# Optimization experiments

Hardware: AMD Instinct MI355X
Metric: run time of the kernel (lower is better)

The kernel has to match this reference:

```python
"""Two layers of a hybrid causal decoder trunk.

Each layer (all sub-layers adaLN-conditioned on c and pre-RMSNormed):
  x += 0.5 * g1 * SwiGLU_1(mod(rmsnorm(x)))                 # macaron half-step FFN
  h  = mod(rmsnorm(x))
  p  = h @ W_in  -> partitioned into [dilated-attn q,k,v | diff-attn q,k,v | conv GLU]
  A  = LongNet dilated sliding-window attention, patterns (128,1),(512,4),(2048,16),
       per-head outputs combined by softmax denominators (QK-norm, T5 bias)
  B  = differential attention, dense causal, 128-query blocks (QK-norm, T5 bias)
  C  = Conformer conv module (GLU -> causal depthwise conv k=31 -> LayerNorm -> swish)
  y  = sum_i sigmoid(h W_g_i) * (branch_i @ W_b_i);  x += g2 * (y @ W_out)
  x += 0.5 * g3 * SwiGLU_2(mod(rmsnorm(x)))                 # macaron half-step FFN
Inputs: x (BATCH, SEQ, D_MODEL), c (BATCH, D_MODEL), stacked per-layer weights.
Output: (BATCH, SEQ, D_MODEL).
"""
import math
import jax, jax.numpy as jnp
from jax import lax

D_MODEL = 1024
BATCH = 4
SEQ = 4096
DEPTH = 2

HEAD_DIM = 64
HA = 8
DIL_PATTERNS = ((128, 1), (512, 4), (2048, 16))
HB = 4
C_CONV = 512
CONV_K = 31
D_FF = 2816
N_BUCKETS = 32
REL_MAX_DIST = 2048
BLK = 128
MIX_W = 512
A_W = HA * HEAD_DIM
B_W = HB * 2 * HEAD_DIM
IN_W = 3 * A_W + 3 * B_W + 2 * C_CONV
N_BRANCH = 3
EPS = 1e-6
NEG = -1e30


def rmsnorm(x, g):
    xf = x.astype(jnp.float32)
    y = xf * lax.rsqrt(jnp.mean(xf * xf, axis=-1, keepdims=True) + EPS)
    return (y * g.astype(jnp.float32)).astype(x.dtype)


def layernorm(x, g, b):
    xf = x.astype(jnp.float32)
    mu = jnp.mean(xf, axis=-1, keepdims=True)
    var = jnp.mean(jnp.square(xf - mu), axis=-1, keepdims=True)
    y = (xf - mu) * lax.rsqrt(var + EPS) * g.astype(jnp.float32) + b.astype(jnp.float32)
    return y.astype(x.dtype)


def modulate(h, shift, scale):
    return h * (1.0 + scale[:, None, :]) + shift[:, None, :]


def swiglu(h, w_up, w_down):
    gate, up = jnp.split(h @ w_up, 2, axis=-1)
    return (jax.nn.silu(gate) * up) @ w_down


def t5_bucket(dist):
    """Causal T5 bucket of a non-negative int32 distance."""
    max_exact = N_BUCKETS // 2
    d = jnp.maximum(dist.astype(jnp.float32), 1.0)
    large = max_exact + (jnp.log(d / max_exact) / math.log(REL_MAX_DIST / max_exact)
                         * (N_BUCKETS - max_exact)).astype(jnp.int32)
    large = jnp.minimum(large, N_BUCKETS - 1)
    return jnp.where(dist < max_exact, dist, large)


def dilated_window_attn(q, k, v, window, dilation, bias_table):
    """Causal dilated sliding window: query t reads t, t-d, ..., t-window.
    Keys are gathered by stride (residue classes mod d), then a banded block
    attention over each subsequence. q,k,v: (B,S,H,hd). Returns o (B,S,H,hd) f32
    and log-denominator lse (B,S,H) f32."""
    b, s, h, hd = q.shape
    steps = window // dilation
    L = s // dilation
    nb = -(-L // BLK)
    Lp = nb * BLK

    def to_sub(t):
        t = t.reshape(b, L, dilation, h, hd).transpose(0, 2, 3, 1, 4)
        t = jnp.pad(t, ((0, 0), (0, 0), (0, 0), (0, Lp - L), (0, 0)))
        return t.reshape(b, dilation, h, nb, BLK, hd)

    def with_prev(t):
        prev = jnp.pad(t[:, :, :, :-1], ((0, 0), (0, 0), (0, 0), (1, 0), (0, 0), (0, 0)))
        return jnp.concatenate([prev, t], axis=-2)

    qs = to_sub(q)
    kw = with_prev(to_sub(k))
    vw = with_prev(to_sub(v))
    logits = jnp.einsum('bdhnqc,bdhnkc->bdhnqk', qs, kw).astype(jnp.float32) / math.sqrt(hd)
    i = jnp.arange(BLK)[:, None]
    j = jnp.arange(2 * BLK)[None, :]
    rel = i + BLK - j
    valid = ((rel >= 0) & (rel <= steps))[None] & ((jnp.arange(nb)[:, None, None] > 0) | (j >= BLK)[None])
    bias = jnp.moveaxis(bias_table[t5_bucket(jnp.maximum(rel, 0) * dilation)], -1, 0)
    logits = jnp.where(valid, logits + bias[:, None].astype(jnp.float32), NEG)
    m = jnp.max(logits, axis=-1, keepdims=True)
    p = jnp.exp(logits - m)
    den = jnp.sum(p, axis=-1, keepdims=True)
    o = jnp.einsum('bdhnqk,bdhnkc->bdhnqc', p.astype(vw.dtype), vw).astype(jnp.float32) / den
    lse = (m + jnp.log(den))[..., 0]
    o = o.reshape(b, dilation, h, Lp, hd)[:, :, :, :L].transpose(0, 3, 1, 2, 4).reshape(b, s, h, hd)
    lse = lse.reshape(b, dilation, h, Lp)[:, :, :, :L].transpose(0, 3, 1, 2).reshape(b, s, h)
    return o, lse


def dilated_mixer(q, k, v, bias_table):
    outs, lses = [], []
    for window, dilation in DIL_PATTERNS:
        o, lse = dilated_window_attn(q, k, v, window, dilation, bias_table)
        outs.append(o)
        lses.append(lse)
    w = jax.nn.softmax(jnp.stack(lses), axis=0)
    o = jnp.sum(w[..., None] * jnp.stack(outs), axis=0)
    return o.astype(q.dtype)


def diff_attention(q, k, v, lam, bias_table):
    """Causal differential attention. q,k: (B,S,HB,2,hd); v: (B,S,HB,2hd)."""
    b, s, h, _, hd = q.shape
    nb = s // BLK
    qb = q.reshape(b, nb, BLK, h, 2, hd).transpose(1, 0, 3, 4, 2, 5)
    kt = k.transpose(0, 2, 3, 1, 4)
    vt = v.transpose(0, 2, 1, 3)
    kpos = jnp.arange(s)
    scale = 1.0 / math.sqrt(hd)

    def block(args):
        n, qblk = args
        qpos = n * BLK + jnp.arange(BLK)
        dist = qpos[:, None] - kpos[None, :]
        logits = jnp.einsum('bhcqd,bhckd->bhcqk', qblk, kt).astype(jnp.float32) * scale
        bias = jnp.moveaxis(bias_table[t5_bucket(jnp.maximum(dist, 0))], -1, 0)
        logits = jnp.where(dist >= 0, logits + bias[None, :, None].astype(jnp.float32), NEG)
        p = jax.nn.softmax(logits, axis=-1)
        a = p[:, :, 0] - lam * p[:, :, 1]
        return jnp.einsum('bhqk,bhkd->bhqd', a.astype(vt.dtype), vt)

    out = lax.map(block, (jnp.arange(nb), qb))
    return out.transpose(1, 0, 3, 2, 4).reshape(b, s, h, 2 * hd)


def conv_module(u, conv_w, conv_b, ln_g, ln_b):
    u1, u2 = jnp.split(u, 2, axis=-1)
    u = u1 * jax.nn.sigmoid(u2)
    y = lax.conv_general_dilated(u, conv_w[:, None, :].astype(u.dtype), window_strides=(1,),
                                 padding=[(CONV_K - 1, 0)],
                                 dimension_numbers=('NWC', 'WIO', 'NWC'),
                                 feature_group_count=u.shape[-1]) + conv_b
    return jax.nn.silu(layernorm(y, ln_g, ln_b))


def token_mixer(h, l, rel_bias, w_in, qk_gain, lambda_vec, subln_g, conv_w, conv_b,
                conv_ln_g, conv_ln_b, w_branch, w_gate, b_gate, w_out):
    b, s, d = h.shape
    proj = h @ w_in
    qa, ka, va, qb, kb, vb, u = jnp.split(
        proj, [A_W, 2 * A_W, 3 * A_W, 3 * A_W + B_W, 3 * A_W + 2 * B_W, 3 * A_W + 3 * B_W], axis=-1)
    qa = rmsnorm(qa.reshape(b, s, HA, HEAD_DIM), qk_gain[0])
    ka = rmsnorm(ka.reshape(b, s, HA, HEAD_DIM), qk_gain[1])
    va = va.reshape(b, s, HA, HEAD_DIM)
    y_a = dilated_mixer(qa, ka, va, rel_bias[:, :HA]).reshape(b, s, A_W)
    lam_init = 0.8 - 0.6 * math.exp(-0.3 * l)
    lv = lambda_vec.astype(jnp.float32)
    lam = jnp.exp(jnp.sum(lv[0] * lv[1])) - jnp.exp(jnp.sum(lv[2] * lv[3])) + lam_init
    qb = rmsnorm(qb.reshape(b, s, HB, 2, HEAD_DIM), qk_gain[2:4])
    kb = rmsnorm(kb.reshape(b, s, HB, 2, HEAD_DIM), qk_gain[4:6])
    vb = vb.reshape(b, s, HB, 2 * HEAD_DIM)
    ob = diff_attention(qb, kb, vb, lam, rel_bias[:, HA:])
    y_b = (rmsnorm(ob, subln_g) * (1.0 - lam_init)).reshape(b, s, B_W)
    y_c = conv_module(u, conv_w, conv_b, conv_ln_g, conv_ln_b)
    ys = jnp.einsum('gbsm,gmd->bsgd', jnp.stack([y_a, y_b, y_c]), w_branch)
    gates = jax.nn.sigmoid(h @ w_gate + b_gate).reshape(b, s, N_BRANCH, d)
    return jnp.sum(gates * ys, axis=2) @ w_out


def setup_inputs(seed: int = 0) -> dict:
    key = jax.random.key(seed)
    ks = jax.random.split(key, 20)

    def nrm(k, shape, scale):
        return jax.random.normal(k, shape, jnp.float32) * scale

    D = D_MODEL
    return {
        "x": nrm(ks[0], (BATCH, SEQ, D), 1.0),
        "c": nrm(ks[1], (BATCH, D), 1.0),
        "rel_bias": nrm(ks[2], (N_BUCKETS, HA + HB), 0.2),
        "w_ada": nrm(ks[3], (DEPTH, D, 9 * D), 0.5 * D ** -0.5),
        "b_ada": nrm(ks[4], (DEPTH, 9 * D), 0.02),
        "norm_g": 1.0 + nrm(ks[5], (DEPTH, 3, D), 0.02),
        "w_ffn_in": nrm(ks[6], (DEPTH, 2, D, 2 * D_FF), D ** -0.5),
        "w_ffn_out": nrm(ks[7], (DEPTH, 2, D_FF, D), D_FF ** -0.5),
        "w_in": nrm(ks[8], (DEPTH, D, IN_W), D ** -0.5),
        "qk_gain": 1.0 + nrm(ks[9], (DEPTH, 6, HEAD_DIM), 0.02),
        "lambda_vec": nrm(ks[10], (DEPTH, 4, HEAD_DIM), 0.1),
        "subln_g": 1.0 + nrm(ks[11], (DEPTH, 2 * HEAD_DIM), 0.02),
        "conv_w": nrm(ks[12], (DEPTH, CONV_K, C_CONV), CONV_K ** -0.5),
        "conv_b": nrm(ks[13], (DEPTH, C_CONV), 0.02),
        "conv_ln_g": 1.0 + nrm(ks[14], (DEPTH, C_CONV), 0.02),
        "conv_ln_b": nrm(ks[15], (DEPTH, C_CONV), 0.02),
        "w_branch": nrm(ks[16], (DEPTH, N_BRANCH, MIX_W, D), MIX_W ** -0.5),
        "w_gate": nrm(ks[17], (DEPTH, D, N_BRANCH * D), D ** -0.5),
        "b_gate": nrm(ks[18], (DEPTH, N_BRANCH * D), 0.02),
        "w_out": nrm(ks[19], (DEPTH, D, D), D ** -0.5),
    }


def reference(x, c, rel_bias, w_ada, b_ada, norm_g, w_ffn_in, w_ffn_out, w_in, qk_gain,
              lambda_vec, subln_g, conv_w, conv_b, conv_ln_g, conv_ln_b, w_branch, w_gate,
              b_gate, w_out):
    b, s, d = x.shape
    for l in range(DEPTH):
        mod = (jnp.einsum('bd,de->be', jax.nn.silu(c), w_ada[l]) + b_ada[l]).reshape(b, 9, d)
        h = modulate(rmsnorm(x, norm_g[l, 0]), mod[:, 0], mod[:, 1])
        x = x + 0.5 * mod[:, 2][:, None] * swiglu(h, w_ffn_in[l, 0], w_ffn_out[l, 0])
        h = modulate(rmsnorm(x, norm_g[l, 1]), mod[:, 3], mod[:, 4])
        y = token_mixer(h, l, rel_bias, w_in[l], qk_gain[l], lambda_vec[l], subln_g[l],
                        conv_w[l], conv_b[l], conv_ln_g[l], conv_ln_b[l], w_branch[l],
                        w_gate[l], b_gate[l], w_out[l])
        x = x + mod[:, 5][:, None] * y
        h = modulate(rmsnorm(x, norm_g[l, 2]), mod[:, 6], mod[:, 7])
        x = x + 0.5 * mod[:, 8][:, None] * swiglu(h, w_ffn_in[l, 1], w_ffn_out[l, 1])
    return x
```

## Files before the change

### kernel.hip

```cpp
#include <hip/hip_runtime.h>
#include <hip/hip_cooperative_groups.h>
#include <cstdint>
#include <cstdio>
namespace cg = cooperative_groups;

#define LAS __attribute__((address_space(3)))
typedef unsigned short bf16_t;
typedef short bf16x8 __attribute__((ext_vector_type(8)));
typedef short s16x4 __attribute__((ext_vector_type(4)));
typedef float f32x2 __attribute__((ext_vector_type(2)));
typedef float f32x4 __attribute__((ext_vector_type(4)));
typedef float f32x16 __attribute__((ext_vector_type(16)));
typedef unsigned u32x2 __attribute__((ext_vector_type(2)));
typedef unsigned u32x4 __attribute__((ext_vector_type(4)));
typedef __bf16 bf16x2_t __attribute__((ext_vector_type(2)));

constexpr int BATCH = 4, SEQ = 4096, DM = 1024, M = BATCH * SEQ, DEPTH = 2;
constexpr int DFF = 2816, NUP = 2 * DFF;
constexpr int PROJ_W = 3584;
constexpr int GATE_W = 3072, Y_W = 1536, NIN = 7168;
constexpr int C_QA = 0, C_KA = 512, C_VA = 1024, C_QB = 1536, C_KB = 2048, C_VB = 2560, C_U = 3072;
constexpr float LOG2E = 1.4426950408889634f;
constexpr float QSCALE = 0.125f * LOG2E;
constexpr float NEGBIG = -1e30f;
// ... 94 lines not shown
    Unit cur, nxt; int ui = 0;
    if (!S.next(0, cur)) return;
    f32x4 acc[2][2][4][2];
#pragma unroll
    for (int a = 0; a < 2; ++a)
#pragma unroll
        for (int b = 0; b < 2; ++b)
#pragma unroll
            for (int m = 0; m < 4; ++m)
#pragma unroll
                for (int n = 0; n < 2; ++n) acc[a][b][m][n] = (f32x4){0.f, 0.f, 0.f, 0.f};
    bf16x8 At[4][2], B0[2][2], B1[2][2];
    const char* cA = (const char*)g.A + (size_t)cur.pm * tstepA + (size_t)cur.z * g.zA * 2; const char* cB = (const char*)g.Bt + (size_t)cur.pn * tstepB + (size_t)cur.z * g.zB * 2;
    PG8_STAGE(PG8_SB(0, 0), cB, voffB); PG8_STAGE(PG8_SB(0, 1), cB + hstepB, voffB); PG8_STAGE(PG8_SA(0, 0), cA, voffA); PG8_STAGE(PG8_SA(0, 1), cA + hstepA, voffA);
    if (wr == 1) PG8_BAR;
    PG8_WAIT_V(2); PG8_BAR;
    PG8_STAGE(PG8_SB(1, 0), cB + kstep, voffB); PG8_STAGE(PG8_SA(1, 0), cA + kstep, voffA); PG8_STAGE(PG8_SB(1, 1), cB + hstepB + kstep, voffB);
    PG8_WAIT_V(6); PG8_BAR;
    for (;;) {
        const bool has_next = S.next(ui + 1, nxt);
        const char* nA = has_next ? (const char*)g.A + (size_t)nxt.pm * tstepA + (size_t)nxt.z * g.zA * 2 : cA; const char* nB = has_next ? (const char*)g.Bt + (size_t)nxt.pn * tstepB + (size_t)nxt.z * g.zB * 2 : cB;
        for (int t = 0; t < nt; t += 2) {
            const bool last = (t == nt - 2);
            const char* a1 = cA + (size_t)(t + 1) * kstep;
            const char* a2 = last ? nA : cA + (size_t)(t + 2) * kstep; const char* b2 = last ? nB : cB + (size_t)(t + 2) * kstep;
            const char* a3 = a2 + kstep; const char* b3 = b2 + kstep;
            PG8_LDB(B0, 0, 0); PG8_LDB(B1, 0, 1); PG8_SCHED; PG8_LDA(At, 0, 0); PG8_STAGE(PG8_SA(1, 1), a1 + hstepA, voffA);
            PG8_WAIT_V(8); PG8_WAIT_L(0); PG8_BAR; PG8_MMA(0, 0, At, B0); PG8_MMA(0, 1, At, B1); PG8_BAR; PG8_SCHED;
            PG8_LDA(At, 0, 1); PG8_STAGE(PG8_SB(0, 0), b2, voffB); PG8_STAGE(PG8_SB(0, 1), b2 + hstepB, voffB); PG8_STAGE(PG8_SA(0, 0), a2, voffA);
            PG8_WAIT_V(8); PG8_WAIT_L(0); PG8_BAR; PG8_MMA(1, 0, At, B0); PG8_MMA(1, 1, At, B1); PG8_BAR; PG8_SCHED;
            PG8_LDB(B0, 1, 0); PG8_LDB(B1, 1, 1); PG8_SCHED; PG8_LDA(At, 1, 0); PG8_STAGE(PG8_SA(0, 1), a2 + hstepA, voffA);
            PG8_WAIT_V(8); PG8_WAIT_L(0); PG8_BAR; PG8_MMA(0, 0, At, B0); PG8_MMA(0, 1, At, B1); PG8_BAR; PG8_SCHED;
            PG8_LDA(At, 1, 1); PG8_STAGE(PG8_SB(1, 0), b3, voffB); PG8_STAGE(PG8_SB(1, 1), b3 + hstepB, voffB); PG8_STAGE(PG8_SA(1, 0), a3, voffA);
            PG8_WAIT_V(8); PG8_WAIT_L(0); PG8_BAR; PG8_MMA(1, 0, At, B0); PG8_MMA(1, 1, At, B1); PG8_BAR; PG8_SCHED;
        }
        if (wr == 0) PG8_BAR;
        E(acc, cur, wr, wc, fr, fq);
        if (!has_next) break;
#pragma unroll
        for (int a = 0; a < 2; ++a)
#pragma unroll
            for (int b = 0; b < 2; ++b)
#pragma unroll
                for (int m = 0; m < 4; ++m)
#pragma unroll
                    for (int n = 0; n < 2; ++n) acc[a][b][m][n] = (f32x4){0.f, 0.f, 0.f, 0.f};
        cur = nxt; cA = nA; cB = nB; ++ui;
        if (wr == 1) PG8_BAR;
    }
    PG8_WAIT_V(0);
    PG8_BAR;
#undef PG8_SA
#undef PG8_SB
#undef PG8_STAGE
#undef PG8_LDA
#undef PG8_LDB
#undef PG8_MMA
#undef PG8_WAIT_V
#undef PG8_WAIT_L
#undef PG8_BAR
#undef PG8_SCHED
}

__device__ __forceinline__ u32x4 pack8(const f32x4 a, const f32x4 b) { u32x4 w; w.x = pk2(a[0], a[1]); w.y = pk2(a[2], a[3]); w.z = pk2(b[0], b[1]); w.w = pk2(b[2], b[3]); return w; }

struct EpiSwiGLU {
    static constexpr bool PERM = true;
    bf16_t* O;
    __device__ __forceinline__ void operator()(const f32x4 (&acc)[2][2][4][2], const Unit& u, int wr, int wc, int fr, int fq) const {
        const int row0 = u.pm * BM + wr * 64 + fr, col0 = u.pn * HALF + wc * 32 + 8 * fq;
#pragma unroll
        for (int ai = 0; ai < 2; ++ai)
#pragma unroll
            for (int m = 0; m < 4; ++m) {
                f32x4 h0, h1;
#pragma unroll
                for (int i = 0; i < 4; ++i) { h0[i] = siluf_(acc[ai][0][m][0][i]) * acc[ai][1][m][0][i]; h1[i] = siluf_(acc[ai][0][m][1][i]) * acc[ai][1][m][1][i]; }
                *(u32x4*)(O + (size_t)(row0 + ai * HALF + m * 16) * DFF + col0) = pack8(h0, h1);
            }
    }
};
struct EpiResidual {
    static constexpr bool PERM = false;
    float* out; const float* gvec; float coef;
    __device__ __forceinline__ void operator()(const f32x4 (&acc)[2][2][4][2], const Unit& u, int wr, int wc, int fr, int fq) const {
        const int row0 = u.pm * BM + wr * 64 + fr, col0 = u.pn * BM + wc * 32 + 4 * fq; const int b = u.pm >> 4;
        f32x4 gv[2][2];
#pragma unroll
        for (int bj = 0; bj < 2; ++bj)
#pragma unroll
            for (int n = 0; n < 2; ++n) gv[bj][n] = *(const f32x4*)(gvec + (size_t)b * 9216 + col0 + bj * HALF + n * 16) * coef;
#pragma unroll
        for (int ai = 0; ai < 2; ++ai)
#pragma unroll
            for (int m = 0; m < 4; ++m) { float* rowp = out + (size_t)(row0 + ai * HALF + m * 16) * DM + col0;
#pragma unroll
                for (int bj = 0; bj < 2; ++bj)
#pragma unroll
                    for (int n = 0; n < 2; ++n) { float* p = rowp + bj * HALF + n * 16; *(f32x4*)p = *(const f32x4*)p + gv[bj][n] * acc[ai][bj][m][n]; } }
    }
};
struct EpiInGate {
    static constexpr bool PERM = true;
    bf16_t* proj; bf16_t* gates; const float* bgate;
    __device__ __forceinline__ void operator()(const f32x4 (&acc)[2][2][4][2], const Unit& u, int wr, int wc, int fr, int fq) const {
        const int row0 = u.pm * BM + wr * 64 + fr; const int cw = wc * 32 + 8 * fq;
        if (u.pn < 12) {
#pragma unroll
            for (int ai = 0; ai < 2; ++ai)
#pragma unroll
                for (int m = 0; m < 4; ++m) { bf16_t* rp = proj + (size_t)(row0 + ai * HALF + m * 16) * PROJ_W + u.pn * BM + cw;
#pragma unroll
                    for (int bj = 0; bj < 2; ++bj) *(u32x4*)(rp + bj * HALF) = pack8(acc[ai][bj][m][0], acc[ai][bj][m][1]); }
        } else if (u.pn < 16) {
#pragma unroll
            for (int ai = 0; ai < 2; ++ai)
#pragma unroll
                for (int m = 0; m < 4; ++m) { f32x4 h0, h1;
#pragma unroll
                    for (int i = 0; i < 4; ++i) { h0[i] = acc[ai][0][m][0][i] * sigmoidf_(acc[ai][1][m][0][i]); h1[i] = acc[ai][0][m][1][i] * sigmoidf_(acc[ai][1][m][1][i]); }
                    *(u32x4*)(proj + (size_t)(row0 + ai * HALF + m * 16) * PROJ_W + C_U + (u.pn - 12) * HALF + cw) = pack8(h0, h1); }
        } else {
            const int cb = (u.pn - 16) * BM + cw;
            f32x4 bv[2][2];
#pragma unroll
            for (int bj = 0; bj < 2; ++bj) { bv[bj][0] = *(const f32x4*)(bgate + cb + bj * HALF); bv[bj][1] = *(const f32x4*)(bgate + cb + bj * HALF + 4); }
#pragma unroll
            for (int ai = 0; ai < 2; ++ai)
#pragma unroll
                for (int m = 0; m < 4; ++m) { bf16_t* rp = gates + (size_t)(row0 + ai * HALF + m * 16) * GATE_W + cb;
#pragma unroll
                    for (int bj = 0; bj < 2; ++bj) { f32x4 h0, h1;
#pragma unroll
                        for (int i = 0; i < 4; ++i) { h0[i] = sigmoidf_(acc[ai][bj][m][0][i] + bv[bj][0][i]); h1[i] = sigmoidf_(acc[ai][bj][m][1][i] + bv[bj][1][i]); }
                        *(u32x4*)(rp + bj * HALF) = pack8(h0, h1); } }
        }
    }
};
struct EpiBranch {
    static constexpr bool PERM = true;
    const bf16_t* gates; float* tmp; bf16_t* merged;
    __device__ __forceinline__ void operator()(const f32x4 (&acc)[2][2][4][2], const Unit& u, int wr, int wc, int fr, int fq) const {
        const int row0 = u.pm * BM + wr * 64 + fr; const int cb = u.pn * BM + wc * 32 + 8 * fq; const int z = u.z;
#pragma unroll
        for (int ai = 0; ai < 2; ++ai)
#pragma unroll
            for (int m = 0; m < 4; ++m) { const size_t row = (size_t)(row0 + ai * HALF + m * 16);
#pragma unroll
                for (int bj = 0; bj < 2; ++bj) {
                    const u32x4 gw = *(const u32x4*)(gates + row * GATE_W + z * 1024 + cb + bj * HALF);
                    f32x4 t0, t1;
                    t0[0] = bf_lo(gw.x) * acc[ai][bj][m][0][0]; t0[1] = bf_hi(gw.x) * acc[ai][bj][m][0][1]; t0[2] = bf_lo(gw.y) * acc[ai][bj][m][0][2]; t0[3] = bf_hi(gw.y) * acc[ai][bj][m][0][3];
                    t1[0] = bf_lo(gw.z) * acc[ai][bj][m][1][0]; t1[1] = bf_hi(gw.z) * acc[ai][bj][m][1][1]; t1[2] = bf_lo(gw.w) * acc[ai][bj][m][1][2]; t1[3] = bf_hi(gw.w) * acc[ai][bj][m][1][3];
                    float* tp = tmp + row * DM + cb + bj * HALF;
                    if (z > 0) { t0 += *(const f32x4*)tp; t1 += *(const f32x4*)(tp + 4); }
                    if (z < 2) { *(f32x4*)tp = t0; *(f32x4*)(tp + 4) = t1; }
                    else *(u32x4*)(merged + row * DM + cb + bj * HALF) = pack8(t0, t1);
                } }
    }
};
}

struct Ctx {
    LAS unsigned char* lds;
    int tid, lane, wave, G, vcu, bx;
    const float* const* in;
    float* out; unsigned char* ws;
};
#define WSP(T, off) ((T*)(C.ws + (off)))
__device__ __forceinline__ Ctx rectx(const Ctx& C0) { Ctx C = C0; int t = threadIdx.x; asm volatile("" : "+v"(t)); C.tid = t; C.lane = t & 63; C.wave = __builtin_amdgcn_readfirstlane(t >> 6);
    int z = 0; asm volatile("" : "+s"(z)); C.G += z; C.bx += z; C.vcu += z; C.ws += z; C.out += z; C.in += z; C.lds += z; return C; }

__device__ __forceinline__ void transpose_item(const float* W, int ldw, int srccol0, int k0, bf16_t* WT, int K, int dstrow0, LAS float* scr, int lane) {
#pragma unroll 8
    for (int i = 0; i < 32; ++i) { const int kk = 2 * i + (lane >> 5); scr[kk * 33 + (lane & 31)] = W[(size_t)(k0 + kk) * ldw + srccol0 + (lane & 31)]; }
    asm volatile("s_waitcnt lgkmcnt(0)" ::: "memory");
    const int c = lane & 7;
#pragma unroll
    for (int j = 0; j < 4; ++j) { const int n = (lane >> 3) + 8 * j; const LAS float* s = scr + (8 * c) * 33 + n;
        u32x4 o; o.x = pk2(s[0 * 33], s[1 * 33]); o.y = pk2(s[2 * 33], s[3 * 33]); o.z = pk2(s[4 * 33], s[5 * 33]); o.w = pk2(s[6 * 33], s[7 * 33]);
        *(u32x4*)(WT + (size_t)(dstrow0 + n) * K + k0 + 8 * c) = o; }
    asm volatile("s_waitcnt lgkmcnt(0)" ::: "memory");
}
__device__ __forceinline__ int up_srccol(int n0) { const int tile = n0 >> 8, half = (n0 >> 7) & 1, j = n0 & 127; return half * DFF + tile * 128 + j; }
__device__ __forceinline__ int win_srccol(int n0) { if (n0 < 3072) return n0; const int t = (n0 - 3072) >> 8, half = ((n0 - 3072) >> 7) & 1, j = n0 & 127; return 3072 + half * 512 + t * 128 + j; }

__device__ __forceinline__ void convert_weights(const Ctx& C0, int l) {
    const Ctx C = rectx(C0);
    LAS float* scr = (LAS float*)(C.lds + C.wave * 16384);
    const int gw = C.vcu * 8 + C.wave, NGW = C.G * 8;
    constexpr int I_UP = (DM / 64) * (NUP / 32), I_DN = (DFF / 64) * (DM / 32), I_INA = (DM / 64) * (4096 / 32), I_INB = (DM / 64) * (3072 / 32), I_BRN = (512 / 64) * (DM / 32), I_OUTN = (DM / 64) * (DM / 32);
    constexpr int NITEMS = 2 * I_UP + 2 * I_DN + I_INA + I_INB + 3 * I_BRN + I_OUTN;
    const float* wffin = C.in[I_WFFIN] + (size_t)l * 2 * DM * NUP;
    const float* wffout = C.in[I_WFFOUT] + (size_t)l * 2 * DFF * DM;
    const float* win = C.in[I_WIN] + (size_t)l * DM * 4096;
    const float* wgate = C.in[I_WGATE] + (size_t)l * DM * 3072;
    const float* wbr = C.in[I_WBR] + (size_t)l * 3 * 512 * DM;
    const float* wout = C.in[I_WOUT] + (size_t)l * DM * DM;
    for (int it = gw; it < NITEMS; it += NGW) {
        int r = it;
        if (r < 2 * I_UP) { const int f = r / I_UP; r -= f * I_UP; const int nblk = NUP / 32, kb = r / nblk, nb = r % nblk;
            transpose_item(wffin + (size_t)f * DM * NUP, NUP, up_srccol(nb * 32), kb * 64, WSP(bf16_t, f ? W_UP1 : W_UP0), DM, nb * 32, scr, C.lane); continue; }
        r -= 2 * I_UP;
        if (r < 2 * I_DN) { const int f = r / I_DN; r -= f * I_DN; const int nblk = DM / 32, kb = r / nblk, nb = r % nblk;
            transpose_item(wffout + (size_t)f * DFF * DM, DM, nb * 32, kb * 64, WSP(bf16_t, f ? W_DN1 : W_DN0), DFF, nb * 32, scr, C.lane); continue; }
        r -= 2 * I_DN;
        if (r < I_INA) { const int nblk = 4096 / 32, kb = r / nblk, nb = r % nblk;
            transpose_item(win, 4096, win_srccol(nb * 32), kb * 64, WSP(bf16_t, W_IN), DM, nb * 32, scr, C.lane); continue; }
        r -= I_INA;
        if (r < I_INB) { const int nblk = 3072 / 32, kb = r / nblk, nb = r % nblk;
            transpose_item(wgate, 3072, nb * 32, kb * 64, WSP(bf16_t, W_IN), DM, 4096 + nb * 32, scr, C.lane); continue; }
        r -= I_INB;
        if (r < 3 * I_BRN) { const int gI = r / I_BRN; r -= gI * I_BRN; const int nblk = DM / 32, kb = r / nblk, nb = r % nblk;
            transpose_item(wbr + (size_t)gI * 512 * DM, DM, nb * 32, kb * 64, WSP(bf16_t, W_BR) + (size_t)gI * DM * 512, 512, nb * 32, scr, C.lane); continue; }
        r -= 3 * I_BRN;
        { const int nblk = DM / 32, kb = r / nblk, nb = r % nblk;
            transpose_item(wout, DM, nb * 32, kb * 64, WSP(bf16_t, W_OUT), DM, nb * 32, scr, C.lane); }
    }
}

__device__ __forceinline__ void prologue_misc(const Ctx& C0) {
    const Ctx C = rectx(C0);
    const int gtid = C.bx * NTHREADS + C.tid, NT = C.G * NTHREADS;
    {
        const f32x4* s = (const f32x4*)C.in[I_X]; f32x4* d = (f32x4*)C.out;
        for (int i = gtid; i < M * DM / 4; i += NT) d[i] = s[i];
    }
    {
        const float* relb = C.in[I_RELB];
        float* ta = WSP(float, WS_TBLA); float* tb = WSP(float, WS_TBLB);
        for (int i = gtid; i < 3 * 8 * 192; i += NT) { const int p = i / (8 * 192), h = (i / 192) % 8, idx = i % 192, rel = idx - 32; const int dil = (p == 0) ? 1 : (p == 1 ? 4 : 16);
            ta[i] = (rel >= 0 && rel <= 128) ? relb[t5_bucket(rel * dil) * 12 + h] * LOG2E : NEGBIG; }
        for (int i = gtid; i < 4 * 4224; i += NT) { const int h = i / 4224, dist = (i % 4224) - 128;
            tb[i] = (dist >= 0) ? relb[t5_bucket(dist) * 12 + 8 + h] * LOG2E : NEGBIG; }
        if (gtid < DEPTH) { const float* lv = C.in[I_LAMV] + gtid * 256; float a = 0.f, b = 0.f;
            for (int i = 0; i < 64; ++i) { a += lv[i] * lv[64 + i]; b += lv[128 + i] * lv[192 + i]; }
            const float lam_init = 0.8f - 0.6f * expf(-0.3f * (float)gtid);
            WSP(float, WS_LAM)[gtid] = expf(a) - expf(b) + lam_init; }
    }
    {
        LAS float* sc = (LAS float*)C.lds;
        LAS float* red = (LAS float*)(C.lds + 16384);
        const float* cin = C.in[I_C];
        for (int i = C.tid; i < 4096; i += NTHREADS) sc[i] = siluf_(cin[i]);
        __syncthreads();
        for (int it = C.bx; it < 2 * 144; it += C.G) {
            const int l = it / 144, cb = it % 144; const int e = cb * 64 + C.lane;
            const float* w = C.in[I_WADA] + (size_t)l * DM * 9216 + e;
            float a0 = 0.f, a1 = 0.f, a2 = 0.f, a3 = 0.f; const int d0 = C.wave * 128;
#pragma unroll 8
            for (int d = 0; d < 128; ++d) { const float wv = w[(size_t)(d0 + d) * 9216]; a0 += sc[d0 + d] * wv; a1 += sc[1024 + d0 + d] * wv; a2 += sc[2048 + d0 + d] * wv; a3 += sc[3072 + d0 + d] * wv; }
            red[(C.wave * 4 + 0) * 64 + C.lane] = a0; red[(C.wave * 4 + 1) * 64 + C.lane] = a1; red[(C.wave * 4 + 2) * 64 + C.lane] = a2; red[(C.wave * 4 + 3) * 64 + C.lane] = a3;
            __syncthreads();
            if (C.tid < 256) { const int b = C.tid >> 6, ln = C.tid & 63; float s = 0.f;
#pragma unroll
                for (int w8 = 0; w8 < 8; ++w8) s += red[(w8 * 4 + b) * 64 + ln];
                const int ee = cb * 64 + ln;
                WSP(float, WS_MOD)[((size_t)l * 4 + b) * 9216 + ee] = s + C.in[I_BADA][l * 9216 + ee]; }
            __syncthreads();
        }
    }
}

__device__ __forceinline__ void norm_phase(const Ctx& C0, int l, int which) {
    const Ctx C = rectx(C0);
    const int gw = C.vcu * 8 + C.wave, NGW = C.G * 8;
    const float* g = C.in[I_NORMG] + ((size_t)l * 3 + which) * DM;
    const float* mod = WSP(float, WS_MOD) + (size_t)l * 4 * 9216;
    bf16_t* H = WSP(bf16_t, WS_H);
    for (int row = gw; row < M; row += NGW) {
        const int b = row >> 12;
        const f32x4* xr = (const f32x4*)(C.out + (size_t)row * DM) + C.lane;
        const f32x4* sh = (const f32x4*)(mod + (size_t)b * 9216 + (3 * which) * 1024) + C.lane;
        const f32x4* scl = (const f32x4*)(mod + (size_t)b * 9216 + (3 * which + 1) * 1024) + C.lane;
        const f32x4* gg = (const f32x4*)g + C.lane;
        f32x4 v[4]; float s = 0.f;
#pragma unroll
        for (int j = 0; j < 4; ++j) { v[j] = xr[64 * j]; s += (v[j].x * v[j].x + v[j].y * v[j].y) + (v[j].z * v[j].z + v[j].w * v[j].w); }
        const float rstd = 1.0f / sqrtf(wave_sum(s, C.lane) * (1.0f / DM) + EPS);
        u32x2* o8 = (u32x2*)(H + (size_t)row * DM) + C.lane;
#pragma unroll
        for (int j = 0; j < 4; ++j) { const f32x4 gv = gg[64 * j], sv = scl[64 * j], hv = sh[64 * j];
            f32x4 y = (v[j] * rstd) * gv; y = y * (sv + 1.0f) + hv;
            u32x2 w; w.x = pk2(y.x, y.y); w.y = pk2(y.z, y.w); o8[64 * j] = w; }
    }
}

__device__ __forceinline__ void qknorm_phase(const Ctx& C0, int l) {
    const Ctx C = rectx(C0);
    const int gw = C.vcu * 8 + C.wave, NGW = C.G * 8;
    const float* qkg = C.in[I_QKG] + (size_t)l * 6 * 64;
    bf16_t* proj = WSP(bf16_t, WS_PROJ);
    const int d0 = (C.lane & 7) * 8, grp = C.lane >> 3;
    for (int row = gw; row < M; row += NGW) {
#pragma unroll
        for (int sec = 0; sec < 4; ++sec) {
            const int cbase = (sec == 0) ? C_QA : (sec == 1) ? C_KA : (sec == 2) ? C_QB : C_KB;
            int gi; float sc;
            if (sec == 0) { gi = 0; sc = QSCALE; } else if (sec == 1) { gi = 1; sc = 1.f; } else if (sec == 2) { gi = 2 + (grp & 1); sc = QSCALE; } else { gi = 4 + (grp & 1); sc = 1.f; }
            u32x4* p = (u32x4*)(proj + (size_t)row * PROJ_W + cbase + C.lane * 8);
            const u32x4 w = *p;
            float x[8] = {bf_lo(w.x), bf_hi(w.x), bf_lo(w.y), bf_hi(w.y), bf_lo(w.z), bf_hi(w.z), bf_lo(w.w), bf_hi(w.w)};
            float s = 0.f;
#pragma unroll
            for (int i = 0; i < 8; ++i) s += x[i] * x[i];
            s += shx(s, 1, C.lane); s += shx(s, 2, C.lane); s += shx(s, 4, C.lane);
            const float r = sc / sqrtf(s * (1.0f / 64.0f) + EPS);
            const f32x4 g0 = *(const f32x4*)(qkg + gi * 64 + d0), g1 = *(const f32x4*)(qkg + gi * 64 + d0 + 4);
            u32x4 o; o.x = pk2(x[0] * r * g0.x, x[1] * r * g0.y); o.y = pk2(x[2] * r * g0.z, x[3] * r * g0.w); o.z = pk2(x[4] * r * g1.x, x[5] * r * g1.y); o.w = pk2(x[6] * r * g1.z, x[7] * r * g1.w);
            *p = o;
        }
    }
}

__device__ __forceinline__ void conv_phase(const Ctx& C0, int l) {
    const Ctx C = rectx(C0);
    const bf16_t* proj = WSP(const bf16_t, WS_PROJ); bf16_t* Y = WSP(bf16_t, WS_Y);
    LAS bf16_t* ut = (LAS bf16_t*)C.lds;
    LAS float* yt = (LAS float*)(C.lds + 65536);
    const int c = C.tid;
    float w[31];
#pragma unroll
    for (int j = 0; j < 31; ++j) w[j] = C.in[I_CONVW][((size_t)l * 31 + j) * 512 + c];
    const float cb = C.in[I_CONVB][l * 512 + c];
    const float* lng = C.in[I_CLNG] + l * 512; const float* lnb = C.in[I_CLNB] + l * 512;
    for (int un = C.vcu; un < M / 32; un += C.G) {
        const int row0 = un * 32, t0 = row0 & (SEQ - 1);
        for (int i = C.tid; i < 62 * 64; i += NTHREADS) { const int rr = i >> 6, ch = i & 63; const int t = t0 - 30 + rr;
            u32x4 v = (u32x4){0u, 0u, 0u, 0u};
            if (t >= 0) v = *(const u32x4*)(proj + (size_t)(row0 - 30 + rr) * PROJ_W + C_U + ch * 8);
            *(LAS u32x4*)(ut + rr * 512 + ch * 8) = v; }
        __syncthreads();
#pragma unroll 1
        for (int g8 = 0; g8 < 4; ++g8) {
            float uu[38];
#pragma unroll
            for (int i = 0; i < 38; ++i) uu[i] = __uint_as_float((unsigned)ut[(g8 * 8 + i) * 512 + c] << 16);
#pragma unroll
            for (int i = 0; i < 8; ++i) { float a = cb;
#pragma unroll
                for (int j = 0; j < 31; ++j) a += w[j] * uu[i + j];
                yt[(g8 * 8 + i) * 512 + c] = a; }
        }
        __syncthreads();
#pragma unroll
        for (int rr = 0; rr < 4; ++rr) { const int r = C.wave * 4 + rr; const LAS float* yr = yt + r * 512 + C.lane * 8;
            float x[8]; float s = 0.f;
#pragma unroll
            for (int i = 0; i < 8; ++i) { x[i] = yr[i]; s += x[i]; }
            const float mean = wave_sum(s, C.lane) * (1.0f / 512.0f); float q = 0.f;
#pragma unroll
            for (int i = 0; i < 8; ++i) { x[i] -= mean; q += x[i] * x[i]; }
            const float rstd = 1.0f / sqrtf(wave_sum(q, C.lane) * (1.0f / 512.0f) + EPS);
            float o[8];
#pragma unroll
// ... 78 lines not shown
                for (int s16 = 0; s16 < 2; ++s16) { const int ksg = 2 * (w + s) + s16; const bf16x8 pf = pfrag(S[s], s16);
#pragma unroll
                    for (int dblk = 0; dblk < 2; ++dblk) { const bf16x8 vf = vfrag(Vl + dblk * 24576 + ksg * 1024 + vlane);
                        o[dblk] = __builtin_amdgcn_mfma_f32_32x32x16_bf16(vf, pf, o[dblk], 0, 0, 0); } }
            }
        }
        const float rden = 1.0f / den;
        bf16_t* Op; int opitch;
        if (p == 0) { Op = WSP(bf16_t, WS_Y); opitch = Y_W; } else { Op = WSP(bf16_t, WS_H) + (size_t)(p - 1) * M * 512; opitch = 512; }
        bf16_t* orow = Op + tq * opitch + h * 64;
#pragma unroll
        for (int dblk = 0; dblk < 2; ++dblk)
#pragma unroll
            for (int rg = 0; rg < 4; ++rg) { u32x2 wv; wv.x = pk2(o[dblk][4 * rg] * rden, o[dblk][4 * rg + 1] * rden); wv.y = pk2(o[dblk][4 * rg + 2] * rden, o[dblk][4 * rg + 3] * rden);
                *(u32x2*)(orow + 32 * dblk + 8 * rg + 4 * hi) = wv; }
        if (hi == 0) WSP(float, WS_LSE)[((size_t)p * M + tq) * 8 + h] = mx + log2f(den);
        __syncthreads();
    }
}

__device__ __forceinline__ void combine_phase(const Ctx& C0) {
    const Ctx C = rectx(C0);
    const int gtid = C.bx * NTHREADS + C.tid, NT = C.G * NTHREADS;
    bf16_t* Y = WSP(bf16_t, WS_Y); const bf16_t* O1 = WSP(const bf16_t, WS_H); const bf16_t* O2 = O1 + (size_t)M * 512; const float* lse = WSP(const float, WS_LSE);
    for (int i = gtid; i < M * 64; i += NT) { const int row = i >> 6, c8 = i & 63, h = c8 >> 3;
        const float l0 = lse[(size_t)row * 8 + h], l1 = lse[((size_t)M + row) * 8 + h], l2 = lse[((size_t)2 * M + row) * 8 + h];
        const float mx = fmaxf(l0, fmaxf(l1, l2)); float w0 = fast_exp2(l0 - mx), w1 = fast_exp2(l1 - mx), w2 = fast_exp2(l2 - mx); const float rs = 1.0f / (w0 + w1 + w2); w0 *= rs; w1 *= rs; w2 *= rs;
        u32x4* yp = (u32x4*)(Y + (size_t)row * Y_W + c8 * 8);
        const u32x4 a = *yp, b = *(const u32x4*)(O1 + (size_t)row * 512 + c8 * 8), c = *(const u32x4*)(O2 + (size_t)row * 512 + c8 * 8);
        u32x4 o;
        o.x = pk2(w0 * bf_lo(a.x) + w1 * bf_lo(b.x) + w2 * bf_lo(c.x), w0 * bf_hi(a.x) + w1 * bf_hi(b.x) + w2 * bf_hi(c.x));
        o.y = pk2(w0 * bf_lo(a.y) + w1 * bf_lo(b.y) + w2 * bf_lo(c.y), w0 * bf_hi(a.y) + w1 * bf_hi(b.y) + w2 * bf_hi(c.y));
        o.z = pk2(w0 * bf_lo(a.z) + w1 * bf_lo(b.z) + w2 * bf_lo(c.z), w0 * bf_hi(a.z) + w1 * bf_hi(b.z) + w2 * bf_hi(c.z));
        o.w = pk2(w0 * bf_lo(a.w) + w1 * bf_lo(b.w) + w2 * bf_lo(c.w), w0 * bf_hi(a.w) + w1 * bf_hi(b.w) + w2 * bf_hi(c.w));
        *yp = o; }
}

__device__ __forceinline__ void diff_unit(const Ctx& C, int l, int b, int h, int qb) {
    const bf16_t* proj = WSP(const bf16_t, WS_PROJ);
    LAS float* tbl = (LAS float*)(C.lds + 65536);
    const int lane = C.lane, r32 = lane & 31, hi = lane >> 5, w = C.wave, comp = w >> 2, wq = w & 3;
    const int vlane = ((lane >> 4) & 1) * 32 + (lane & 3) * 8 + (4 * hi + ((lane & 15) >> 2)) * 64;
    const size_t tokbase = (size_t)b * SEQ; const int q0 = qb * 128;
    const int nkt = 2 * (qb + 1);
    for (int i = C.tid; i < 4224; i += NTHREADS) tbl[i] = WSP(const float, WS_TBLB)[h * 4224 + i];
    u32x4 kreg[2], vreg[2];
#define DIFF_LOAD(kt) do { _Pragma("unroll") for (int i_ = 0; i_ < 2; ++i_) { const int idx = C.tid + 512 * i_; \
        { const int cp = idx >> 9, chunk = (idx & 511) >> 6, key = idx & 63; kreg[i_] = *(const u32x4*)(proj + (tokbase + (size_t)(kt) * 64 + key) * PROJ_W + C_KB + h * 128 + cp * 64 + chunk * 8); } \
        { const int dblk = idx >> 8, ks = (idx & 255) >> 6, k16 = (idx & 63) >> 2, c4 = idx & 3; vreg[i_] = *(const u32x4*)(proj + (tokbase + (size_t)(kt) * 64 + ks * 16 + k16) * PROJ_W + C_VB + h * 128 + dblk * 32 + c4 * 8); } } } while (0)
#define DIFF_STORE(buf) do { _Pragma("unroll") for (int i_ = 0; i_ < 2; ++i_) { const int idx = C.tid + 512 * i_; \
        *(LAS u32x4*)(C.lds + (buf) * 32768 + idx * 16) = kreg[i_]; *(LAS u32x4*)(C.lds + (buf) * 32768 + 16384 + idx * 16) = vreg[i_]; } } while (0)
    DIFF_LOAD(0);
    const int qrow = q0 + 32 * wq + r32;
    bf16x8 qf[4];
#pragma unroll
    for (int d0 = 0; d0 < 4; ++d0) qf[d0] = *(const bf16x8*)(proj + (tokbase + qrow) * PROJ_W + C_QB + h * 128 + comp * 64 + d0 * 16 + hi * 8);
    DIFF_STORE(0);
    __syncthreads();
    f32x16 o[4]; o[0] = (f32x16){}; o[1] = (f32x16){}; o[2] = (f32x16){}; o[3] = (f32x16){};
    float mrun = NEGBIG, lrun = 0.f;
#pragma unroll 1
    for (int kt = 0; kt < nkt; ++kt) {
        const int buf = kt & 1;
        if (kt + 1 < nkt) DIFF_LOAD(kt + 1);
        const LAS unsigned char* Kc = C.lds + buf * 32768 + comp * 8192;
        const LAS unsigned char* Vc = C.lds + buf * 32768 + 16384;
        f32x16 S0, S1;
        {
            const LAS float* tb1 = tbl + (qrow - 64 * kt + 128 - 4 * hi - 27 - 32);
#pragma unroll
            for (int rg = 0; rg < 16; ++rg) { S0[rg] = tb1[32 + 27 - ((rg & 3) + 8 * (rg >> 2))]; S1[rg] = tb1[27 - ((rg & 3) + 8 * (rg >> 2))]; }
#pragma unroll
            for (int d0 = 0; d0 < 4; ++d0) {
                const bf16x8 k0 = *(const LAS bf16x8*)(Kc + (2 * d0 + hi) * 1024 + r32 * 16);
                const bf16x8 k1 = *(const LAS bf16x8*)(Kc + (2 * d0 + hi) * 1024 + (32 + r32) * 16);
                S0 = __builtin_amdgcn_mfma_f32_32x32x16_bf16(k0, qf[d0], S0, 0, 0, 0);
                S1 = __builtin_amdgcn_mfma_f32_32x32x16_bf16(k1, qf[d0], S1, 0, 0, 0);
            }
        }
        float mx = NEGBIG;
#pragma unroll
        for (int rg = 0; rg < 16; ++rg) mx = fmaxf(mx, fmaxf(S0[rg], S1[rg]));
        mx = fmaxf(mx, shx(mx, 32, C.lane));
        const float mnew = fmaxf(mrun, mx);
        if (__any(mnew > mrun)) {
            const float alpha = fast_exp2(mrun - mnew);
            lrun *= alpha;
#pragma unroll
            for (int d = 0; d < 4; ++d)
#pragma unroll
                for (int rg = 0; rg < 16; ++rg) o[d][rg] *= alpha;
            mrun = mnew;
        }
        float ps = 0.f;
#pragma unroll
        for (int rg = 0; rg < 16; ++rg) { S0[rg] = fast_exp2(S0[rg] - mrun); S1[rg] = fast_exp2(S1[rg] - mrun); ps += S0[rg] + S1[rg]; }
        lrun += ps;
#pragma unroll
        for (int kk = 0; kk < 2; ++kk)
#pragma unroll
            for (int s16 = 0; s16 < 2; ++s16) { const int ksg = 2 * kk + s16; const bf16x8 pf = pfrag(kk ? S1 : S0, s16);
#pragma unroll
                for (int dblk = 0; dblk < 4; ++dblk) { const bf16x8 vf = vfrag(Vc + dblk * 4096 + ksg * 1024 + vlane);
                    o[dblk] = __builtin_amdgcn_mfma_f32_32x32x16_bf16(vf, pf, o[dblk], 0, 0, 0); } }
        if (kt + 1 < nkt) DIFF_STORE(buf ^ 1);
        __syncthreads();
    }
#undef DIFF_LOAD
#undef DIFF_STORE
    lrun += shx(lrun, 32, C.lane);
    const float rl = 1.0f / lrun;
    const float lam = WSP(const float, WS_LAM)[l];
    const float lam_init = 0.8f - 0.6f * expf(-0.3f * (float)l);
    LAS float* ex = (LAS float*)(C.lds + wq * 16384);
    if (comp == 1) {
#pragma unroll
        for (int dblk = 0; dblk < 4; ++dblk)
#pragma unroll
            for (int rg = 0; rg < 16; ++rg) ex[(32 * dblk + crow(rg, hi)) * 32 + r32] = o[dblk][rg] * rl * lam;
    }
    __syncthreads();
    if (comp == 0) {
        float ss = 0.f;
#pragma unroll
        for (int dblk = 0; dblk < 4; ++dblk)
#pragma unroll
            for (int rg = 0; rg < 16; ++rg) { const float v = o[dblk][rg] * rl - ex[(32 * dblk + crow(rg, hi)) * 32 + r32]; o[dblk][rg] = v; ss += v * v; }
        ss += shx(ss, 32, C.lane);
        const float rs = (1.0f - lam_init) / sqrtf(ss * (1.0f / 128.0f) + EPS);
        const float* sg = C.in[I_SUBLN] + l * 128;
        bf16_t* yrow = WSP(bf16_t, WS_Y) + (tokbase + qrow) * Y_W + 512 + h * 128;
#pragma unroll
        for (int dblk = 0; dblk < 4; ++dblk)
#pragma unroll
            for (int rg = 0; rg < 4; ++rg) { const int d = 32 * dblk + 8 * rg + 4 * hi; const f32x4 g = *(const f32x4*)(sg + d);
                u32x2 wv; wv.x = pk2(o[dblk][4 * rg] * rs * g.x, o[dblk][4 * rg + 1] * rs * g.y); wv.y = pk2(o[dblk][4 * rg + 2] * rs * g.z, o[dblk][4 * rg + 3] * rs * g.w);
                *(u32x2*)(yrow + d) = wv; }
    }
    __syncthreads();
}
__device__ __forceinline__ void diff_phase(const Ctx& C0, int l) {
    const Ctx C = rectx(C0);
    for (int pi = C.vcu; pi < 256; pi += C.G) {
        const int bh = pi >> 4, j = pi & 15;
        diff_unit(C, l, bh >> 2, bh & 3, 31 - j);
        diff_unit(C, l, bh >> 2, bh & 3, j);
    }
}


#define XB_TMO      128
#define XB_XCNT(j)  (256  + 64 * (j))
#define XB_XSUB(j)  (1280 + 64 * (j))
#define XB_XGEN(j)  (2304 + 64 * (j))
#define XB_TOP      3328
#define XB_TOPGEN   3392
#define XCD_BAR_WORDS 3456
#define XB_SPIN_CAP (1u << 18)
__device__ __forceinline__ unsigned xb_ld(unsigned* p)              { return __hip_atomic_load(p, __ATOMIC_RELAXED, __HIP_MEMORY_SCOPE_AGENT); }
__device__ __forceinline__ unsigned xb_add(unsigned* p, unsigned v) { return __hip_atomic_fetch_add(p, v, __ATOMIC_RELAXED, __HIP_MEMORY_SCOPE_AGENT); }
__device__ __forceinline__ unsigned xb_xcc_id() { return (unsigned)__builtin_amdgcn_s_getreg((3 << 11) | 20) & 0xFu; }
#define XB_SPIN(cond, bar) do { unsigned _sp = 0; while (cond) { __builtin_amdgcn_s_sleep(1); \
    if ((++_sp & 255u) == 0u) { if (xb_ld(&(bar)[XB_TMO])) break; if (_sp > XB_SPIN_CAP) { atomicAdd(&(bar)[XB_TMO], 1u); break; } } } } while (0)
struct XcdBarrier { unsigned* bar; unsigned x; volatile LAS unsigned* st; };
__device__ __forceinline__ XcdBarrier xcd_barrier_post(unsigned* bar, volatile LAS unsigned* st) {
    XcdBarrier b; b.bar = bar; b.x = xb_xcc_id(); b.st = st;
    if (threadIdx.x == 0) (void)xb_add(&bar[XB_XCNT(b.x)], 1u);
    return b;
}
__device__ __forceinline__ void xcd_barrier_complete(unsigned* bar, unsigned x, unsigned& nloc, unsigned& nx) {
    const unsigned G = gridDim.x * gridDim.y * gridDim.z;
    unsigned sum, cnt, mine, sp = 0u;
    for (;;) {
        sum = 0u; cnt = 0u; mine = 0u;
#pragma unroll
        for (unsigned j = 0; j < 16; ++j) { const unsigned c = xb_ld(&bar[XB_XCNT(j)]); sum += c; cnt += (c > 0u) ? 1u : 0u; mine = (j == x) ? c : mine; }
        if (sum == G) break;
        __builtin_amdgcn_s_sleep(1);
        if ((++sp & 255u) == 0u) { if (xb_ld(&bar[XB_TMO])) break; if (sp > XB_SPIN_CAP) { atomicAdd(&bar[XB_TMO], 1u); break; } }
    }
    nloc = mine > 0u ? mine : 1u; nx = cnt > 0u ? cnt : 1u;
}
__device__ __forceinline__ void xcd_barrier(const XcdBarrier& b) {
    asm volatile("s_waitcnt vmcnt(0)" ::: "memory");
    __syncthreads();
    if (threadIdx.x == 0) {
        unsigned* bar = b.bar;
        __builtin_amdgcn_s_waitcnt(0);
        unsigned nloc = b.st[0], nx = b.st[1];
        if (nloc == 0u) { xcd_barrier_complete(bar, b.x, nloc, nx); b.st[0] = nloc; b.st[1] = nx; }
        const unsigned old = xb_add(&bar[XB_XSUB(b.x)], 1u);
        const unsigned gen = old / nloc;
        if (old + 1u == (gen + 1u) * nloc) {
            __builtin_amdgcn_fence(__ATOMIC_RELEASE, "agent");
            asm volatile("s_waitcnt vmcnt(0)" ::: "memory");
            const unsigned og = xb_add(&bar[XB_TOP], 1u);
            const unsigned tg = og / nx;
            if (og + 1u == (tg + 1u) * nx) xb_add(&bar[XB_TOPGEN], 1u);
            else XB_SPIN(xb_ld(&bar[XB_TOPGEN]) == tg, bar);
            __builtin_amdgcn_fence(__ATOMIC_ACQUIRE, "agent");
            xb_add(&bar[XB_XGEN(b.x)], 1u);
            asm volatile("s_waitcnt vmcnt(0)" ::: "memory");
        } else {
            XB_SPIN(xb_ld(&bar[XB_XGEN(b.x)]) == gen, bar);
            __builtin_amdgcn_fence(__ATOMIC_ACQUIRE, "agent");
            asm volatile("s_waitcnt vmcnt(0)" ::: "memory");
        }
    }
    __syncthreads();
}
constexpr int LDS_BARST = 131072 + 512;

__global__ void __launch_bounds__(NTHREADS, 2) fwd_megakernel(Params P) {
    extern __shared__ __attribute__((aligned(16))) unsigned char lds_raw[];
    cg::grid_group grid = cg::this_grid();
    Ctx CB;
    CB.lds = (LAS unsigned char*)lds_raw;
    CB.tid = 0; CB.lane = 0; CB.wave = 0;
    CB.G = gridDim.x; CB.bx = blockIdx.x; CB.vcu = (CB.G % 8 == 0) ? (CB.bx % 8) * (CB.G / 8) + CB.bx / 8 : CB.bx;
    CB.in = P.in; CB.out = P.out; CB.ws = P.ws;

    unsigned* barw = (unsigned*)(P.ws + WS_CTL);
    if (blockIdx.x == 0) for (int i = threadIdx.x; i < XCD_BAR_WORDS; i += NTHREADS) __hip_atomic_store(barw + i, 0u, __ATOMIC_RELAXED, __HIP_MEMORY_SCOPE_AGENT);
    volatile LAS unsigned* barst = (volatile LAS unsigned*)(CB.lds + LDS_BARST);
    if (threadIdx.x < 2) barst[threadIdx.x] = 0u;
    __syncthreads();
    XcdBarrier xbar; xbar.bar = barw; xbar.x = 0; xbar.st = barst;
    constexpr int NSTEP = 14;
#pragma unroll 1
    for (int step = 0; step < DEPTH * NSTEP; ++step) {
        const int l = step / NSTEP, s = step - l * NSTEP;
        const Ctx C = rectx(CB);
        const float* modl = WSP(const float, WS_MOD) + (size_t)l * 4 * 9216;
        switch (s) {
        case 0: if (l == 0) prologue_misc(C); convert_weights(C, l); break;
        case 1: norm_phase(C, l, 0); break;
        case 4: norm_phase(C, l, 1); break;
        case 11: norm_phase(C, l, 2); break;
        case 2: case 12: {
            const int f = (s == 12);
            pg8::Gemm g{WSP(const bf16_t, WS_H), WSP(const bf16_t, f ? W_UP1 : W_UP0), DM, DM, DM, 0, 0};
            pg8::TileOrder S; S.init(M, NUP, C.G, C.bx, 1);
            pg8::EpiSwiGLU E{WSP(bf16_t, WS_PROJ)};
            pg8::gemm_phase(C.lds, g, S, E);
        } break;
        case 3: case 13: {
            const int f = (s == 13);
            pg8::Gemm g{WSP(const bf16_t, WS_PROJ), WSP(const bf16_t, f ? W_DN1 : W_DN0), DFF, DFF, DFF, 0, 0};
            pg8::TileOrder S; S.init(M, DM, C.G, C.bx, 1);
            pg8::EpiResidual E{C.out, modl + (f ? 8 : 2) * 1024, 0.5f};
            pg8::gemm_phase(C.lds, g, S, E);
        } break;
        case 5: {
            pg8::Gemm g{WSP(const bf16_t, WS_H), WSP(const bf16_t, W_IN), DM, DM, DM, 0, 0};
            pg8::TileOrder S; S.init(M, NIN, C.G, C.bx, 1);
            pg8::EpiInGate E{WSP(bf16_t, WS_PROJ), WSP(bf16_t, WS_GATES), C.in[I_BGATE] + (size_t)l * GATE_W};
            pg8::gemm_phase(C.lds, g, S, E);
        } break;
        case 6: qknorm_phase(C, l); conv_phase(C, l); break;
        case 7: dilated_phase(C); break;
        case 8: combine_phase(C); diff_phase(C, l); break;
        case 9: {
            pg8::Gemm g{WSP(const bf16_t, WS_Y), WSP(const bf16_t, W_BR), Y_W, 512, 512, 512, (long)DM * 512};
            pg8::TileOrder S; S.init(M, DM, C.G, C.bx, 3);
            pg8::EpiBranch E{WSP(const bf16_t, WS_GATES), WSP(float, WS_PROJ), WSP(bf16_t, WS_H)};
            pg8::gemm_phase(C.lds, g, S, E);
        } break;
        case 10: {
            pg8::Gemm g{WSP(const bf16_t, WS_H), WSP(const bf16_t, W_OUT), DM, DM, DM, 0, 0};
            pg8::TileOrder S; S.init(M, DM, C.G, C.bx, 1);
            pg8::EpiResidual E{C.out, modl + 5 * 1024, 1.0f};
            pg8::gemm_phase(C.lds, g, S, E);
        } break;
        default: break;
        }
        if (step == 0) { grid.sync(); xbar = xcd_barrier_post(barw, barst); }
        else if (step + 1 < DEPTH * NSTEP) xcd_barrier(xbar);
    }
}

extern "C" void kernel_launch(void* const* d_in, const int* in_sizes, int n_in, void* d_out, int out_size, void* d_ws, size_t ws_size, hipStream_t stream) {
    static int grid = 0;
    if (grid == 0) {
        int dev = 0, cus = 0, per_cu = 0;
        if (n_in != 20 || out_size != M * DM || ws_size < WS_END) { fprintf(stderr, "kernel_launch: unexpected problem shape (n_in %d out %d ws %zu)\n", n_in, out_size, ws_size); grid = -1; return; }
        hipGetDevice(&dev);
        hipDeviceGetAttribute(&cus, hipDeviceAttributeMultiprocessorCount, dev);
        hipFuncSetAttribute((const void*)fwd_megakernel, hipFuncAttributeMaxDynamicSharedMemorySize, LDS_BYTES);
        hipOccupancyMaxActiveBlocksPerMultiprocessor(&per_cu, (const void*)fwd_megakernel, NTHREADS, LDS_BYTES);
        (void)hipGetLastError();
        if (per_cu < 1) { fprintf(stderr, "kernel_launch: occupancy query says %d blocks per CU\n", per_cu); per_cu = 1; }
        grid = cus;
    }
    if (grid < 0) return;
    Params p{};
    for (int i = 0; i < 20; ++i) p.in[i] = (const float*)d_in[i];
    p.out = (float*)d_out; p.ws = (unsigned char*)d_ws; p.dbg = 0; p.pad = 0;
    void* args[] = {&p};
    hipError_t e = hipLaunchCooperativeKernel((const void*)fwd_megakernel, dim3(grid), dim3(NTHREADS), args, LDS_BYTES, stream);
    if (e != hipSuccess) fprintf(stderr, "cooperative launch failed: %s (grid %d)\n", hipGetErrorString(e), grid);
}
```

Measured before the change: 2.800 ms.

## Drop input copy, keep branch partials in bf16, lazy softmax rescale, add probe

Removes the prologue copy of x into the output and has the first norm and the first residual epilogue read from the input directly. The three-branch accumulation now keeps partial sums in bf16 inside the merged buffer instead of an fp32 temp, which halves that traffic but rounds the partials to bf16. The diff-attention online softmax only rescales when the running max rises by more than 8 (log2 units), skipping most rescales at the cost of exposure to larger exponents. It also adds a compile-time PROBE_STEP hook that repeats one step for timing, disabled by default.

```diff
diff --git a/kernel.hip b/kernel.hip
--- a/kernel.hip
+++ b/kernel.hip
@@ -200,7 +200,7 @@
 };
 struct EpiResidual {
     static constexpr bool PERM = false;
-    float* out; const float* gvec; float coef;
+    const float* src; float* out; const float* gvec; float coef;
     __device__ __forceinline__ void operator()(const f32x4 (&acc)[2][2][4][2], const Unit& u, int wr, int wc, int fr, int fq) const {
         const int row0 = u.pm * BM + wr * 64 + fr, col0 = u.pn * BM + wc * 32 + 4 * fq; const int b = u.pm >> 4;
         f32x4 gv[2][2];
@@ -211,11 +211,11 @@
 #pragma unroll
         for (int ai = 0; ai < 2; ++ai)
 #pragma unroll
-            for (int m = 0; m < 4; ++m) { float* rowp = out + (size_t)(row0 + ai * HALF + m * 16) * DM + col0;
+            for (int m = 0; m < 4; ++m) { float* rowp = out + (size_t)(row0 + ai * HALF + m * 16) * DM + col0; const float* srow = src + (size_t)(row0 + ai * HALF + m * 16) * DM + col0;
 #pragma unroll
                 for (int bj = 0; bj < 2; ++bj)
 #pragma unroll
-                    for (int n = 0; n < 2; ++n) { float* p = rowp + bj * HALF + n * 16; *(f32x4*)p = *(const f32x4*)p + gv[bj][n] * acc[ai][bj][m][n]; } }
+                    for (int n = 0; n < 2; ++n) { float* p = rowp + bj * HALF + n * 16; *(f32x4*)p = *(const f32x4*)(srow + bj * HALF + n * 16) + gv[bj][n] * acc[ai][bj][m][n]; } }
     }
 };
 struct EpiInGate {
@@ -257,7 +257,7 @@
 };
 struct EpiBranch {
     static constexpr bool PERM = true;
-    const bf16_t* gates; float* tmp; bf16_t* merged;
+    const bf16_t* gates; bf16_t* merged;
     __device__ __forceinline__ void operator()(const f32x4 (&acc)[2][2][4][2], const Unit& u, int wr, int wc, int fr, int fq) const {
         const int row0 = u.pm * BM + wr * 64 + fr; const int cb = u.pn * BM + wc * 32 + 8 * fq; const int z = u.z;
 #pragma unroll
@@ -267,13 +267,13 @@
 #pragma unroll
                 for (int bj = 0; bj < 2; ++bj) {
                     const u32x4 gw = *(const u32x4*)(gates + row * GATE_W + z * 1024 + cb + bj * HALF);
+                    u32x4* mp = (u32x4*)(merged + row * DM + cb + bj * HALF);
                     f32x4 t0, t1;
                     t0[0] = bf_lo(gw.x) * acc[ai][bj][m][0][0]; t0[1] = bf_hi(gw.x) * acc[ai][bj][m][0][1]; t0[2] = bf_lo(gw.y) * acc[ai][bj][m][0][2]; t0[3] = bf_hi(gw.y) * acc[ai][bj][m][0][3];
                     t1[0] = bf_lo(gw.z) * acc[ai][bj][m][1][0]; t1[1] = bf_hi(gw.z) * acc[ai][bj][m][1][1]; t1[2] = bf_lo(gw.w) * acc[ai][bj][m][1][2]; t1[3] = bf_hi(gw.w) * acc[ai][bj][m][1][3];
-                    float* tp = tmp + row * DM + cb + bj * HALF;
-                    if (z > 0) { t0 += *(const f32x4*)tp; t1 += *(const f32x4*)(tp + 4); }
-                    if (z < 2) { *(f32x4*)tp = t0; *(f32x4*)(tp + 4) = t1; }
-                    else *(u32x4*)(merged + row * DM + cb + bj * HALF) = pack8(t0, t1);
+                    if (z > 0) { const u32x4 pv = *mp;
+                        t0[0] += bf_lo(pv.x); t0[1] += bf_hi(pv.x); t0[2] += bf_lo(pv.y); t0[3] += bf_hi(pv.y); t1[0] += bf_lo(pv.z); t1[1] += bf_hi(pv.z); t1[2] += bf_lo(pv.w); t1[3] += bf_hi(pv.w); }
+                    *mp = pack8(t0, t1);
                 } }
     }
 };
@@ -341,10 +341,6 @@
     const Ctx C = rectx(C0);
     const int gtid = C.bx * NTHREADS + C.tid, NT = C.G * NTHREADS;
     {
-        const f32x4* s = (const f32x4*)C.in[I_X]; f32x4* d = (f32x4*)C.out;
-        for (int i = gtid; i < M * DM / 4; i += NT) d[i] = s[i];
-    }
-    {
         const float* relb = C.in[I_RELB];
         float* ta = WSP(float, WS_TBLA); float* tb = WSP(float, WS_TBLB);
         for (int i = gtid; i < 3 * 8 * 192; i += NT) { const int p = i / (8 * 192), h = (i / 192) % 8, idx = i % 192, rel = idx - 32; const int dil = (p == 0) ? 1 : (p == 1 ? 4 : 16);
@@ -388,7 +384,7 @@
     bf16_t* H = WSP(bf16_t, WS_H);
     for (int row = gw; row < M; row += NGW) {
         const int b = row >> 12;
-        const f32x4* xr = (const f32x4*)(C.out + (size_t)row * DM) + C.lane;
+        const f32x4* xr = (const f32x4*)(((l == 0 && which == 0) ? C.in[I_X] : C.out) + (size_t)row * DM) + C.lane;
         const f32x4* sh = (const f32x4*)(mod + (size_t)b * 9216 + (3 * which) * 1024) + C.lane;
         const f32x4* scl = (const f32x4*)(mod + (size_t)b * 9216 + (3 * which + 1) * 1024) + C.lane;
         const f32x4* gg = (const f32x4*)g + C.lane;
@@ -633,8 +629,8 @@
 #pragma unroll
         for (int rg = 0; rg < 16; ++rg) mx = fmaxf(mx, fmaxf(S0[rg], S1[rg]));
         mx = fmaxf(mx, shx(mx, 32, C.lane));
-        const float mnew = fmaxf(mrun, mx);
-        if (__any(mnew > mrun)) {
+        if (__any(mx > mrun + 8.0f)) {
+            const float mnew = fmaxf(mrun, mx);
             const float alpha = fast_exp2(mrun - mnew);
             lrun *= alpha;
 #pragma unroll
@@ -760,6 +756,9 @@
     }
     __syncthreads();
 }
+#ifndef PROBE_STEP
+#define PROBE_STEP -1
+#endif
 constexpr int LDS_BARST = 131072 + 512;
 
 __global__ void __launch_bounds__(NTHREADS, 2) fwd_megakernel(Params P) {
@@ -778,9 +777,13 @@
     __syncthreads();
     XcdBarrier xbar; xbar.bar = barw; xbar.x = 0; xbar.st = barst;
     constexpr int NSTEP = 14;
+    constexpr int NS2 = NSTEP + ((PROBE_STEP >= 0) ? 1 : 0);
 #pragma unroll 1
-    for (int step = 0; step < DEPTH * NSTEP; ++step) {
-        const int l = step / NSTEP, s = step - l * NSTEP;
+    for (int step = 0; step < DEPTH * NS2; ++step) {
+        const int l = step / NS2; const int s_ = step - l * NS2;
+        const int s = (PROBE_STEP >= 0 && s_ > PROBE_STEP) ? s_ - 1 : s_;
+        const int rep = (PROBE_STEP >= 0 && s_ == PROBE_STEP + 1) ? 1 : 0;
+        {
         const Ctx C = rectx(CB);
         const float* modl = WSP(const float, WS_MOD) + (size_t)l * 4 * 9216;
         switch (s) {
@@ -799,7 +802,7 @@
             const int f = (s == 13);
             pg8::Gemm g{WSP(const bf16_t, WS_PROJ), WSP(const bf16_t, f ? W_DN1 : W_DN0), DFF, DFF, DFF, 0, 0};
             pg8::TileOrder S; S.init(M, DM, C.G, C.bx, 1);
-            pg8::EpiResidual E{C.out, modl + (f ? 8 : 2) * 1024, 0.5f};
+            pg8::EpiResidual E{(l == 0 && !f && !rep) ? C.in[I_X] : C.out, C.out, modl + (f ? 8 : 2) * 1024, rep ? 0.0f : 0.5f};
             pg8::gemm_phase(C.lds, g, S, E);
         } break;
         case 5: {
@@ -810,23 +813,24 @@
         } break;
         case 6: qknorm_phase(C, l); conv_phase(C, l); break;
         case 7: dilated_phase(C); break;
-        case 8: combine_phase(C); diff_phase(C, l); break;
+        case 8: if (rep == 0) combine_phase(C); diff_phase(C, l); break;
         case 9: {
             pg8::Gemm g{WSP(const bf16_t, WS_Y), WSP(const bf16_t, W_BR), Y_W, 512, 512, 512, (long)DM * 512};
             pg8::TileOrder S; S.init(M, DM, C.G, C.bx, 3);
-            pg8::EpiBranch E{WSP(const bf16_t, WS_GATES), WSP(float, WS_PROJ), WSP(bf16_t, WS_H)};
+            pg8::EpiBranch E{WSP(const bf16_t, WS_GATES), WSP(bf16_t, WS_H)};
             pg8::gemm_phase(C.lds, g, S, E);
         } break;
         case 10: {
             pg8::Gemm g{WSP(const bf16_t, WS_H), WSP(const bf16_t, W_OUT), DM, DM, DM, 0, 0};
             pg8::TileOrder S; S.init(M, DM, C.G, C.bx, 1);
-            pg8::EpiResidual E{C.out, modl + 5 * 1024, 1.0f};
+            pg8::EpiResidual E{C.out, C.out, modl + 5 * 1024, rep ? 0.0f : 1.0f};
             pg8::gemm_phase(C.lds, g, S, E);
         } break;
         default: break;
         }
+        }
         if (step == 0) { grid.sync(); xbar = xcd_barrier_post(barw, barst); }
-        else if (step + 1 < DEPTH * NSTEP) xcd_barrier(xbar);
+        else if (step + 1 < DEPTH * NS2) xcd_barrier(xbar);
     }
 }
 
```

Result: faster. 2.714 ms (-3.1%).
